# Performance work log

Measured on AMD Instinct MI355X. Metric: run time of the kernel, lower is better.

The kernel has to match this reference:

```python
import jax
import jax.numpy as jnp
from jax import lax
import numpy as np

D_MODEL = 1024
BATCH = 2
SEQ = 8192
DEPTH = 2

MIX_WIDTH = D_MODEL // 2
N_BRANCH = 3
NORM_EPS = 1e-6

SGU_GROUPS = 4
SGU_CHUNK = 128
SGU_WIDTH = MIX_WIDTH
SGU_GROUP_DIM = SGU_WIDTH // SGU_GROUPS

SWA_HEADS = 8
SWA_KV_HEADS = 2
SWA_HEAD_DIM = MIX_WIDTH // SWA_HEADS
SWA_GROUP = SWA_HEADS // SWA_KV_HEADS
WINDOW = 128
ROPE_THETA = 500000.0
ROPE_DIM = SWA_HEAD_DIM // 4

DN_HEADS = 4
DN_HEAD_DIM = MIX_WIDTH // DN_HEADS
DN_CONV = 4
DN_CHUNK = 64

D_FF = ((8 * D_MODEL // 3 + 255) // 256) * 256

IN_WIDTHS = (SGU_WIDTH, SGU_WIDTH,
             SWA_HEADS * SWA_HEAD_DIM, SWA_KV_HEADS * SWA_HEAD_DIM, SWA_KV_HEADS * SWA_HEAD_DIM,
             3 * MIX_WIDTH, MIX_WIDTH, DN_HEADS, DN_HEADS,
             N_BRANCH * D_MODEL)
IN_COLS = sum(IN_WIDTHS)


def rmsnorm(x, g):
    xf = x.astype(jnp.float32)
    y = xf * lax.rsqrt(jnp.mean(xf * xf, axis=-1, keepdims=True) + NORM_EPS)
    return (y * g.astype(jnp.float32)).astype(x.dtype)


def layernorm(x, g, b):
    xf = x.astype(jnp.float32)
    xc = xf - jnp.mean(xf, axis=-1, keepdims=True)
    y = xc * lax.rsqrt(jnp.mean(xc * xc, axis=-1, keepdims=True) + NORM_EPS)
    return (y * g.astype(jnp.float32) + b.astype(jnp.float32)).astype(x.dtype)


def l2norm(x):
    return x * lax.rsqrt(jnp.sum(x * x, axis=-1, keepdims=True) + NORM_EPS)


def split_columns(t):
    parts, start = [], 0
    for w in IN_WIDTHS:
        parts.append(t[..., start:start + w])
        start += w
    return parts


def rotary_tables(positions):
    inv_freq = ROPE_THETA ** (-jnp.arange(0, ROPE_DIM, 2, dtype=jnp.float32) / ROPE_DIM)
    ang = positions.astype(jnp.float32)[..., None] * inv_freq
    return jnp.cos(ang)[:, :, None, :], jnp.sin(ang)[:, :, None, :]


def apply_partial_rope(x, cos, sin):
    half = ROPE_DIM // 2
    x1, x2, rest = x[..., :half], x[..., half:ROPE_DIM], x[..., ROPE_DIM:]
    c, s = cos.astype(x.dtype), sin.astype(x.dtype)
    return jnp.concatenate([x1 * c - x2 * s, x2 * c + x1 * s, rest], axis=-1)


def spatial_gating(u, v, ln_g, ln_b, w_s, b_s):
    B_, S_ = u.shape[:2]
    nc = S_ // SGU_CHUNK
    vn = layernorm(v, ln_g, ln_b).reshape(B_, nc, SGU_CHUNK, SGU_GROUPS, SGU_GROUP_DIM)
    causal = jnp.tril(jnp.ones((SGU_CHUNK, SGU_CHUNK), dtype=bool))
    w_causal = jnp.where(causal, w_s, 0.0).astype(vn.dtype)
    mixed = jnp.einsum('gts,bnsgc->bntgc', w_causal, vn) + b_s.T.astype(vn.dtype)[None, None, :, :, None]
    return u * mixed.reshape(B_, S_, SGU_WIDTH)


def sliding_window_attention(q, k, v, sinks, cos, sin):
    B_, S_ = q.shape[:2]
    nc = S_ // WINDOW
    q = apply_partial_rope(q, cos, sin) * (SWA_HEAD_DIM ** -0.5)
    k = apply_partial_rope(k, cos, sin)
    qb = q.reshape(B_, nc, WINDOW, SWA_KV_HEADS, SWA_GROUP, SWA_HEAD_DIM)

    def band(t):
        cur = t.reshape(B_, nc, WINDOW, SWA_KV_HEADS, SWA_HEAD_DIM)
        prev = jnp.concatenate([jnp.zeros_like(cur[:, :1]), cur[:, :-1]], axis=1)
        return jnp.concatenate([prev, cur], axis=2)

    kb, vb = band(k), band(v)
    logits = jnp.einsum('bnqkgd,bnskd->bnkgqs', qb, kb).astype(jnp.float32)
    qi = jnp.arange(WINDOW)[:, None]
    sj = jnp.arange(2 * WINDOW)[None, :]
    diff = qi + WINDOW - sj
    in_band = (diff >= 0) & (diff < WINDOW)
    valid = (jnp.arange(nc) > 0)[:, None, None] | (sj >= WINDOW)[None]
    mask = in_band[None] & valid
    logits = jnp.where(mask[None, :, None, None], logits, -jnp.inf)
    sink = jnp.broadcast_to(sinks.astype(jnp.float32).reshape(1, 1, SWA_KV_HEADS, SWA_GROUP, 1, 1),
                            logits.shape[:-1] + (1,))
    probs = jax.nn.softmax(jnp.concatenate([logits, sink], axis=-1), axis=-1)[..., :-1]
    out = jnp.einsum('bnkgqs,bnskd->bnqkgd', probs.astype(vb.dtype), vb)
    return out.reshape(B_, S_, SWA_HEADS * SWA_HEAD_DIM)


def causal_short_conv(x, w):
    S_ = x.shape[1]
    xp = jnp.pad(x, ((0, 0), (DN_CONV - 1, 0), (0, 0)))
    out = xp[:, 0:S_] * w[0]
    for i in range(1, DN_CONV):
        out = out + xp[:, i:i + S_] * w[i]
    return jax.nn.silu(out)


def gated_deltanet(qkv, z, beta_logit, a_logit, conv_w, a_log, dt_bias, norm_g):
    B_, S_ = qkv.shape[:2]
    in_dtype = qkv.dtype
    nt = S_ // DN_CHUNK
    H, hd, C = DN_HEADS, DN_HEAD_DIM, DN_CHUNK
    qkv = causal_short_conv(qkv, conv_w).astype(jnp.float32)
    q = l2norm(qkv[..., :MIX_WIDTH].reshape(B_, S_, H, hd)) * (hd ** -0.5)
    k = l2norm(qkv[..., MIX_WIDTH:2 * MIX_WIDTH].reshape(B_, S_, H, hd))
    v = qkv[..., 2 * MIX_WIDTH:].reshape(B_, S_, H, hd)
    beta = jax.nn.sigmoid(beta_logit.astype(jnp.float32))
    g = -jnp.exp(a_log.astype(jnp.float32)) * jax.nn.softplus(a_logit.astype(jnp.float32) + dt_bias.astype(jnp.float32))

    def to_chunks(t):
        t = t.reshape((B_, nt, C) + t.shape[2:])
        return jnp.swapaxes(jnp.swapaxes(t, 0, 1), 2, 3)

    q, k, v, beta, g = to_chunks(q), to_chunks(k), to_chunks(v), to_chunks(beta), to_chunks(g)
    gc = jnp.cumsum(g, axis=-1)
    tril = jnp.tril(jnp.ones((C, C), dtype=bool))
    strict = jnp.tril(jnp.ones((C, C), dtype=bool), -1)
    decay = jnp.exp(jnp.where(tril, gc[..., :, None] - gc[..., None, :], -jnp.inf))
    k_beta = k * beta[..., None]
    lower = jnp.where(strict, jnp.einsum('nbhid,nbhjd->nbhij', k_beta, k) * decay, 0.0)
    a_mat = lower + jnp.eye(C, dtype=jnp.float32)
    rhs = jnp.concatenate([v * beta[..., None], k_beta * jnp.exp(gc)[..., None]], axis=-1)
    sol = lax.linalg.triangular_solve(a_mat, rhs, left_side=True, lower=True, unit_diagonal=True)
    u_c, w_c = sol[..., :hd], sol[..., hd:]
    attn = jnp.einsum('nbhid,nbhjd->nbhij', q, k) * decay
    q_dec = q * jnp.exp(gc)[..., None]
    k_dec = k * jnp.exp(gc[..., -1:] - gc)[..., None]
    c_dec = jnp.exp(gc[..., -1])

    def step(state, xs):
        qd, wc, uc, at, kd, cd = xs
        v_new = uc - jnp.einsum('bhcd,bhde->bhce', wc, state)
        o_c = jnp.einsum('bhcd,bhde->bhce', qd, state) + jnp.einsum('bhij,bhje->bhie', at, v_new)
        state = state * cd[..., None, None] + jnp.einsum('bhcd,bhce->bhde', kd, v_new)
        return state, o_c

    state0 = jnp.zeros((B_, H, hd, hd), dtype=jnp.float32)
    _, o = lax.scan(step, state0, (q_dec, w_c, u_c, attn, k_dec, c_dec))
    o = jnp.swapaxes(jnp.swapaxes(o, 0, 1), 2, 3).reshape(B_, S_, H, hd)
    o = rmsnorm(o, norm_g) * jax.nn.silu(z.astype(jnp.float32).reshape(B_, S_, H, hd))
    return o.reshape(B_, S_, MIX_WIDTH).astype(in_dtype)


def setup_inputs(seed: int = 0) -> dict:
    key = jax.random.key(seed)
    ks = jax.random.split(key, 20)
    f32 = jnp.float32

    def nrm(k, shape, scale):
        return jax.random.normal(k, shape, dtype=f32) * scale

    dt = jnp.exp(jax.random.uniform(ks[11], (DEPTH, DN_HEADS), dtype=f32,
                                    minval=np.log(1e-3), maxval=np.log(1e-1)))
    return {
        'x': nrm(ks[0], (BATCH, SEQ, D_MODEL), 1.0),
        'positions': jnp.broadcast_to(jnp.arange(SEQ, dtype=jnp.int32), (BATCH, SEQ)),
        'attn_norm': 1.0 + nrm(ks[1], (DEPTH, D_MODEL), 0.02),
        'w_in': nrm(ks[2], (DEPTH, D_MODEL, IN_COLS), D_MODEL ** -0.5),
        'sgu_ln_g': 1.0 + nrm(ks[3], (DEPTH, SGU_WIDTH), 0.02),
        'sgu_ln_b': nrm(ks[4], (DEPTH, SGU_WIDTH), 0.02),
        'sgu_w': nrm(ks[5], (DEPTH, SGU_GROUPS, SGU_CHUNK, SGU_CHUNK), SGU_CHUNK ** -0.5),
        'sgu_b': 1.0 + nrm(ks[6], (DEPTH, SGU_GROUPS, SGU_CHUNK), 0.02),
        'attn_sinks': nrm(ks[7], (DEPTH, SWA_HEADS), 0.5),
        'dn_conv_w': nrm(ks[8], (DEPTH, DN_CONV, 3 * MIX_WIDTH), DN_CONV ** -0.5),
        'dn_a_log': jnp.log(jax.random.uniform(ks[9], (DEPTH, DN_HEADS), dtype=f32, minval=1.0, maxval=16.0)),
        'dn_dt_bias': dt + jnp.log(-jnp.expm1(-dt)),
        'dn_norm': 1.0 + nrm(ks[10], (DEPTH, DN_HEAD_DIM), 0.02),
        'w_branch': nrm(ks[12], (DEPTH, N_BRANCH, MIX_WIDTH, D_MODEL), MIX_WIDTH ** -0.5),
        'w_out': nrm(ks[13], (DEPTH, D_MODEL, D_MODEL), D_MODEL ** -0.5),
        'ffn_norm': 1.0 + nrm(ks[14], (DEPTH, D_MODEL), 0.02),
        'w_gate_up': nrm(ks[15], (DEPTH, D_MODEL, 2 * D_FF), D_MODEL ** -0.5),
        'w_down': nrm(ks[16], (DEPTH, D_FF, D_MODEL), D_FF ** -0.5),
        'final_norm': 1.0 + nrm(ks[17], (D_MODEL,), 0.02),
    }


def reference(x, positions, attn_norm, w_in, sgu_ln_g, sgu_ln_b, sgu_w, sgu_b, attn_sinks,
              dn_conv_w, dn_a_log, dn_dt_bias, dn_norm, w_branch, w_out, ffn_norm,
              w_gate_up, w_down, final_norm):
    B_, S_ = x.shape[:2]
    cos, sin = rotary_tables(positions)
    for layer in range(DEPTH):
        h = rmsnorm(x, attn_norm[layer])
        proj = jnp.einsum('bsd,dc->bsc', h, w_in[layer])
        u_a, v_a, q_b, k_b, v_b, qkv_c, z_c, beta_c, a_c, gate_pre = split_columns(proj)
        out_a = spatial_gating(jax.nn.gelu(u_a), jax.nn.gelu(v_a), sgu_ln_g[layer], sgu_ln_b[layer],
                               sgu_w[layer], sgu_b[layer])
        out_b = sliding_window_attention(q_b.reshape(B_, S_, SWA_HEADS, SWA_HEAD_DIM),
                                         k_b.reshape(B_, S_, SWA_KV_HEADS, SWA_HEAD_DIM),
                                         v_b.reshape(B_, S_, SWA_KV_HEADS, SWA_HEAD_DIM),
                                         attn_sinks[layer], cos, sin)
        out_c = gated_deltanet(qkv_c, z_c, beta_c, a_c, dn_conv_w[layer], dn_a_log[layer],
                               dn_dt_bias[layer], dn_norm[layer])
        branches = jnp.stack([out_a, out_b, out_c], axis=0)
        branch_d = jnp.einsum('nbsc,ncd->nbsd', branches, w_branch[layer])
        gates = jax.nn.sigmoid(gate_pre.reshape(B_, S_, N_BRANCH, D_MODEL))
        merged = jnp.einsum('bsnd,nbsd->bsd', gates, branch_d)
        x = x + jnp.einsum('bsd,de->bse', merged, w_out[layer])
        h2 = rmsnorm(x, ffn_norm[layer])
        gu = jnp.einsum('bsd,df->bsf', h2, w_gate_up[layer])
        x = x + jnp.einsum('bsf,fd->bsd', jax.nn.silu(gu[..., :D_FF]) * gu[..., D_FF:], w_down[layer])
    return rmsnorm(x, final_norm)
```

## Files before the change

kernel.hip:

```cpp
#include <hip/hip_runtime.h>
#include <hip/hip_cooperative_groups.h>
#include <cstdio>
#include <cstdint>
namespace cg = cooperative_groups;
namespace pg8 {
#define PG8_LAS __attribute__((address_space(3)))
typedef unsigned short bf16_t;
typedef short bf16x8 __attribute__((ext_vector_type(8)));
typedef float f32x4 __attribute__((ext_vector_type(4)));
typedef unsigned u32x4 __attribute__((ext_vector_type(4)));
constexpr int BM = 256, BK = 64, HALF = 128, HTB = HALF * BK * 2  , STAGE_BYTES = 8 * HTB, NXCD = 8, WGM = 8;

__host__ __device__ __forceinline__ int lds_byte(int r, int c) { const int st = (r >> 4) * 2 + (c >> 5), rr = r & 15, cc = c & 31, ob = rr * 64 + cc * 2; return st * 1024 + (ob ^ (((ob >> 9) & 1) << 5)); }
__host__ __device__ __forceinline__ void stage_rc(int b, int& R, int& C) { const int st = b / 1024, sb = b % 1024, swz = sb ^ (((sb >> 9) & 1) << 5); R = (st >> 1) * 16 + swz / 64; C = (st & 1) * 32 + (swz % 64) / 2; }
__host__ __device__ __forceinline__ int perm32(int rho) { const int n = rho >> 4, i = rho & 15; return 8 * (i >> 2) + 4 * n + (i & 3); }

struct Unit { int pm, pn, idx; };
struct Gemm { const bf16_t* A; const bf16_t* Bt; int M, N, K; };

struct StaticOrder {
    int nM, nN, nwg, G, c;
    __host__ __device__ void init(int M, int N, int G_, int c_) { nM = M / BM; nN = N / BM; nwg = nM * nN; G = G_; c = c_; }
    __host__ __device__ bool next(int i, Unit& u) const {
        const long L = (long)i * G + c; if (L >= nwg) return false;
        int wgid = (int)L; { const int q = nwg / NXCD, r = nwg % NXCD, xcd = wgid % NXCD, off = wgid / NXCD; wgid = (xcd < r ? xcd * (q + 1) : r * (q + 1) + (xcd - r) * q) + off; }
        const int nig = WGM * nN, gid = wgid / nig, fm = gid * WGM, gsz = (nM - fm) < WGM ? (nM - fm) : WGM;
        u.pm = fm + ((wgid % nig) % gsz); u.pn = (wgid % nig) / gsz; u.idx = i; return true;
    }
    __device__ __forceinline__ void a_ready(const Unit&) const {}
    __device__ __forceinline__ void done(const Unit&) const {}
};

typedef float f32x2 __attribute__((ext_vector_type(2)));
typedef __bf16 bf16v2 __attribute__((ext_vector_type(2)));
typedef unsigned u32x2 __attribute__((ext_vector_type(2)));
__device__ __forceinline__ unsigned pk2(float lo, float hi) { f32x2 v = {lo, hi}; bf16v2 r = __builtin_convertvector(v, bf16v2); return __builtin_bit_cast(unsigned, r); }
__device__ __forceinline__ float bflo(unsigned w) { return __uint_as_float(w << 16); }
__device__ __forceinline__ float bfhi(unsigned w) { return __uint_as_float(w & 0xffff0000u); }
__device__ __forceinline__ float fast_sigmoid(float x) { return __builtin_amdgcn_rcpf(1.0f + __expf(-x)); }
__device__ __forceinline__ float gelu_tanh(float x) { const float u = 1.5957691216f * (x + 0.044715f * x * x * x); return x * fast_sigmoid(u); }
constexpr float NORM_EPS = 1e-6f;
__device__ __forceinline__ float row_rstd(const float* rowsq, int row) {
    const f32x4* p = (const f32x4*)(rowsq + (size_t)row * 16); const f32x4 a = p[0], b = p[1], c = p[2], d = p[3];
    const float s = ((a.x + a.y) + (a.z + a.w)) + ((b.x + b.y) + (b.z + b.w)) + ((c.x + c.y) + (c.z + c.w)) + ((d.x + d.y) + (d.z + d.w));
    return __builtin_amdgcn_rsqf(s * (1.0f / 1024.0f) + NORM_EPS);
}
constexpr int LRS_OFF = STAGE_BYTES, LRS_MAX_UNITS = 8;
template <class Sched> __device__ __forceinline__ void prep_rstd(PG8_LAS unsigned char* lds, const Sched& S, const float* rowsq) {
    PG8_LAS float* t = (PG8_LAS float*)(lds + LRS_OFF); Unit u;
#pragma unroll 1
    for (int i = 0; i < LRS_MAX_UNITS; ++i) { if (!S.next(i, u)) break; if (threadIdx.x < 256) t[i * 256 + threadIdx.x] = row_rstd(rowsq, u.pm * BM + threadIdx.x); asm volatile("" ::: "memory"); }
    __syncthreads();
}
struct EpiProj {
    static constexpr bool PERM = true, AFTER_DRAIN = false;
    bf16_t *uv, *qkvb, *qkvc, *z; const PG8_LAS float* lrs;
    __device__ __forceinline__ void operator()(const f32x4 (&acc)[2][2][4][2], const Unit& u, int wr, int wc, int fr, int fq) const {
        const int pn = u.pn; bf16_t* base; int ldc, colt; bool act = false;
        if (pn < 4) { base = uv; ldc = 1024; colt = pn * 256; act = true; }
        else if (pn < 7) { base = qkvb; ldc = 768; colt = (pn - 4) * 256; }
        else if (pn < 13) { base = qkvc; ldc = 1536; colt = (pn - 7) * 256; }
        else { base = z; ldc = 512; colt = (pn - 13) * 256; }
        const int row0 = u.pm * BM + wr * 64 + fr, col0 = colt + wc * 32 + 8 * fq;
#pragma unroll
        for (int ai = 0; ai < 2; ++ai)
#pragma unroll
            for (int m = 0; m < 4; ++m) { const int row = row0 + ai * HALF + m * 16; const float rs = lrs[u.idx * 256 + (row - u.pm * BM)]; bf16_t* rowp = base + (size_t)row * ldc + col0;
#pragma unroll
                for (int bj = 0; bj < 2; ++bj) { f32x4 v0 = acc[ai][bj][m][0] * rs, v1 = acc[ai][bj][m][1] * rs;
                    if (act) {
#pragma unroll
                        for (int j = 0; j < 4; ++j) { v0[j] = gelu_tanh(v0[j]); v1[j] = gelu_tanh(v1[j]); } }
                    u32x4 w; w.x = pk2(v0[0], v0[1]); w.y = pk2(v0[2], v0[3]); w.z = pk2(v1[0], v1[1]); w.w = pk2(v1[2], v1[3]);
                    *(u32x4*)(rowp + bj * HALF) = w; } }
    }
};
struct EpiSig {
    static constexpr bool PERM = true, AFTER_DRAIN = false;
    bf16_t* sig; const PG8_LAS float* lrs;
    __device__ __forceinline__ void operator()(const f32x4 (&acc)[2][2][4][2], const Unit& u, int wr, int wc, int fr, int fq) const {
        const int row0 = u.pm * BM + wr * 64 + fr, col0 = u.pn * BM + wc * 32 + 8 * fq;
#pragma unroll
        for (int ai = 0; ai < 2; ++ai)
#pragma unroll
            for (int m = 0; m < 4; ++m) { const int row = row0 + ai * HALF + m * 16; const float rs = lrs[u.idx * 256 + (row - u.pm * BM)]; bf16_t* rowp = sig + (size_t)row * 1024 + col0;
#pragma unroll
                for (int bj = 0; bj < 2; ++bj) { f32x4 v0 = acc[ai][bj][m][0] * rs, v1 = acc[ai][bj][m][1] * rs;
#pragma unroll
                    for (int j = 0; j < 4; ++j) { v0[j] = fast_sigmoid(v0[j]); v1[j] = fast_sigmoid(v1[j]); }
                    u32x4 w; w.x = pk2(v0[0], v0[1]); w.y = pk2(v0[2], v0[3]); w.z = pk2(v1[0], v1[1]); w.w = pk2(v1[2], v1[3]);
                    *(u32x4*)(rowp + bj * HALF) = w; } }
    }
};
template <int MODE> struct EpiMerge {
    static constexpr bool PERM = true, AFTER_DRAIN = false;
    bf16_t* sig; float* mf;
    __device__ __forceinline__ void operator()(const f32x4 (&acc)[2][2][4][2], const Unit& u, int wr, int wc, int fr, int fq) const {
        const int row0 = u.pm * BM + wr * 64 + fr, col0 = u.pn * BM + wc * 32 + 8 * fq;
#pragma unroll
        for (int ai = 0; ai < 2; ++ai)
#pragma unroll
            for (int m = 0; m < 4; ++m) { const size_t off = (size_t)(row0 + ai * HALF + m * 16) * 1024 + col0;
#pragma unroll
                for (int bj = 0; bj < 2; ++bj) { const u32x4 s = *(const u32x4*)(sig + off + bj * HALF);
                    f32x4 v0 = acc[ai][bj][m][0], v1 = acc[ai][bj][m][1];
                    v0[0] *= bflo(s.x); v0[1] *= bfhi(s.x); v0[2] *= bflo(s.y); v0[3] *= bfhi(s.y); v1[0] *= bflo(s.z); v1[1] *= bfhi(s.z); v1[2] *= bflo(s.w); v1[3] *= bfhi(s.w);
                    float* mp = mf + off + bj * HALF;
                    if (MODE >= 1) { v0 += *(const f32x4*)mp; v1 += *(const f32x4*)(mp + 4); }
                    if (MODE <= 1) { *(f32x4*)mp = v0; *(f32x4*)(mp + 4) = v1; }
                    else { u32x4 w; w.x = pk2(v0[0], v0[1]); w.y = pk2(v0[2], v0[3]); w.z = pk2(v1[0], v1[1]); w.w = pk2(v1[2], v1[3]); *(u32x4*)(sig + off + bj * HALF) = w; } } }
    }
};
template <bool F32OUT> struct EpiResid {
    static constexpr bool PERM = true, AFTER_DRAIN = false;
    bf16_t* xb; float* rowsq; float* xout;
    __device__ __forceinline__ void operator()(const f32x4 (&acc)[2][2][4][2], const Unit& u, int wr, int wc, int fr, int fq) const {
        const int row0 = u.pm * BM + wr * 64 + fr, col0 = u.pn * BM + wc * 32 + 8 * fq;
#pragma unroll
        for (int ai = 0; ai < 2; ++ai)
#pragma unroll
            for (int m = 0; m < 4; ++m) { const int row = row0 + ai * HALF + m * 16; const size_t off = (size_t)row * 1024 + col0; float ss = 0.f;
#pragma unroll
                for (int bj = 0; bj < 2; ++bj) { const u32x4 xo = *(const u32x4*)(xb + off + bj * HALF);
                    f32x4 v0 = acc[ai][bj][m][0], v1 = acc[ai][bj][m][1];
                    v0[0] += bflo(xo.x); v0[1] += bfhi(xo.x); v0[2] += bflo(xo.y); v0[3] += bfhi(xo.y); v1[0] += bflo(xo.z); v1[1] += bfhi(xo.z); v1[2] += bflo(xo.w); v1[3] += bfhi(xo.w);
                    if (F32OUT) { *(f32x4*)(xout + off + bj * HALF) = v0; *(f32x4*)(xout + off + bj * HALF + 4) = v1; }
                    else { u32x4 w; w.x = pk2(v0[0], v0[1]); w.y = pk2(v0[2], v0[3]); w.z = pk2(v1[0], v1[1]); w.w = pk2(v1[2], v1[3]); *(u32x4*)(xb + off + bj * HALF) = w; }
                    ss += ((v0[0] * v0[0] + v0[1] * v0[1]) + (v0[2] * v0[2] + v0[3] * v0[3])) + ((v1[0] * v1[0] + v1[1] * v1[1]) + (v1[2] * v1[2] + v1[3] * v1[3])); }
                ss += __shfl_xor(ss, 16); ss += __shfl_xor(ss, 32);
                if (fq == 0) rowsq[(size_t)row * 16 + u.pn * 4 + wc] = ss; }
    }
};
struct EpiGU {
    static constexpr bool PERM = true, AFTER_DRAIN = false;
    bf16_t* hid; const PG8_LAS float* lrs;
    __device__ __forceinline__ void operator()(const f32x4 (&acc)[2][2][4][2], const Unit& u, int wr, int wc, int fr, int fq) const {
        const int row0 = u.pm * BM + wr * 64 + fr, col0 = u.pn * HALF + wc * 32 + 8 * fq;
#pragma unroll
        for (int ai = 0; ai < 2; ++ai)
#pragma unroll
            for (int m = 0; m < 4; ++m) { const int row = row0 + ai * HALF + m * 16; const float rs = lrs[u.idx * 256 + (row - u.pm * BM)];
                float o[8];
#pragma unroll
// ... 102 lines not shown
        for (int a = 0; a < 2; ++a)
#pragma unroll
            for (int b = 0; b < 2; ++b)
#pragma unroll
                for (int m = 0; m < 4; ++m)
#pragma unroll
                    for (int n = 0; n < 2; ++n) acc[a][b][m][n] = (f32x4){0.f, 0.f, 0.f, 0.f};
        cur = nxt; cA = nA; cB = nB; ++ui;
        if constexpr (ALIGN_EPI) { if (wr == 1) PG8_BAR; }
    }
    PG8_WAIT_V(0);
    if constexpr (!ALIGN_EPI) { if (wr == 0) PG8_BAR; }
    PG8_BAR;
    if constexpr (Epi::AFTER_DRAIN) { E.fused(acc, cur, wr, wc, fr, fq, lds, wid, lane); S.done(cur); }
#undef PG8_SA
#undef PG8_SB
#undef PG8_STAGE
#undef PG8_LDA
#undef PG8_LDB
#undef PG8_MMA
#undef PG8_WAIT_V
#undef PG8_WAIT_L
#undef PG8_BAR
#undef PG8_SCHED
}
}

#ifndef USE_CG_SYNC
#define USE_CG_SYNC 0
#endif
constexpr int NWAVES = 8, NTHR = 512;
constexpr int TT = 16384, SEQ = 8192, DM = 1024, DEPTH = 2, INC = 6920, DFF = 2816;
constexpr int C_QKVC = 1792, C_BETA = 3840, C_GATE = 3848;
constexpr int NMIX = 3840;
constexpr size_t MiB = 1u << 20, KiB = 1u << 10;
constexpr size_t WS_CTL = 0, CTL_ZERO_BYTES = 64 * KiB;
constexpr size_t WS_ROWSQ = 1 * MiB;
constexpr size_t WS_BA = 2 * MiB;
constexpr size_t WS_CD = 2 * MiB + 512 * KiB;
constexpr size_t WS_WBA = WS_CD + 64 * KiB;
constexpr size_t WS_SGUW = 2 * MiB + 768 * KiB;
constexpr size_t WS_WIN = 3 * MiB;
constexpr size_t WS_WG = WS_WIN + 3840 * 1024 * 2;
constexpr size_t WS_WBR = WS_WG + 3072 * 1024 * 2;
constexpr size_t WS_WOUT = WS_WBR + 3 * 1024 * 512 * 2;
constexpr size_t WS_XB = 22 * MiB;
constexpr size_t WS_UV = 54 * MiB;
constexpr size_t WS_QKVB = 86 * MiB;
constexpr size_t WS_WGU = WS_QKVB;
constexpr size_t WS_WDN = WS_QKVB + 5632 * 1024 * 2;
constexpr size_t WS_QKVC = 110 * MiB;
constexpr size_t WS_BR = WS_QKVC;
constexpr size_t WS_Z = 158 * MiB;
constexpr size_t WS_DN = 174 * MiB;
constexpr size_t WS_HID = 110 * MiB;
constexpr size_t WS_END = 246 * MiB;
static_assert(WS_WOUT + 1024 * 1024 * 2 <= WS_XB && WS_WDN + 1024 * 2816 * 2 <= WS_QKVC && WS_HID + (size_t)TT * DFF * 2 <= WS_END && WS_DN + 1024 * 72 * KiB <= WS_END, "ws map");
constexpr int DN_TASK_BYTES = 73728, DN_OFF_W = 0, DN_OFF_QD = 16384, DN_OFF_AT = 32768, DN_OFF_KD = 40960, DN_OFF_U = 57344;
constexpr int LDS_BYTES = 163840, MISC_OFF = LDS_BYTES - 256;

#define LAS __attribute__((address_space(3)))
typedef unsigned short bf16;
typedef float f32x4 __attribute__((ext_vector_type(4)));
typedef float f32x16 __attribute__((ext_vector_type(16)));
typedef short bf16x8 __attribute__((ext_vector_type(8)));
typedef unsigned u32x4 __attribute__((ext_vector_type(4)));
typedef unsigned u32x2 __attribute__((ext_vector_type(2)));
using pg8::pk2; using pg8::bflo; using pg8::bfhi; using pg8::fast_sigmoid; using pg8::NORM_EPS;
#define MFMA32(a, b, c) __builtin_amdgcn_mfma_f32_32x32x16_bf16((a), (b), (c), 0, 0, 0)
__device__ __forceinline__ int crow(int reg, int h) { return (reg & 3) + 8 * (reg >> 2) + 4 * h; }
__device__ __forceinline__ bf16x8 pack_step(const f32x16& x, int s) {
    u32x4 p; p.x = pk2(x[8 * s], x[8 * s + 1]); p.y = pk2(x[8 * s + 2], x[8 * s + 3]); p.z = pk2(x[8 * s + 4], x[8 * s + 5]); p.w = pk2(x[8 * s + 6], x[8 * s + 7]);
    return __builtin_bit_cast(bf16x8, p);
}
__device__ __forceinline__ float wave_sum(float v) {
#pragma unroll
// ... 15 lines not shown
    const int nblk = N / 64, kb = item / nblk, nb = item % nblk, k0 = 64 * kb, n0 = 64 * nb, r4 = lane >> 4, c4 = lane & 15;
    f32x4 v[16];
#pragma unroll
    for (int i = 0; i < 16; ++i) v[i] = *(const f32x4*)(W + (size_t)(k0 + 4 * i + r4) * ldw + ncol0 + n0 + 4 * c4);
    if (kscale) {
#pragma unroll
        for (int i = 0; i < 16; ++i) v[i] = v[i] * kscale[k0 + 4 * i + r4]; }
#pragma unroll
    for (int i = 0; i < 16; ++i) { const int r = 4 * i + r4; *(LAS f32x4*)(scr + r * 68 + ((4 * c4 + 4 * (r >> 3)) & 63)) = v[i]; }
    asm volatile("s_waitcnt lgkmcnt(0)" ::: "memory");
    const int kc = lane & 7, nn = lane >> 3;
#pragma unroll
    for (int j = 0; j < 8; ++j) { const int n = nn + 8 * j; const LAS float* sp = scr + (8 * kc) * 68 + ((n + 4 * kc) & 63);
        u32x4 o; o.x = pk2(sp[0 * 68], sp[1 * 68]); o.y = pk2(sp[2 * 68], sp[3 * 68]); o.z = pk2(sp[4 * 68], sp[5 * 68]); o.w = pk2(sp[6 * 68], sp[7 * 68]);
        const int gn = n0 + n; int dr = gn;
        if (MAP == 1) { const int f = gn < DFF ? gn : gn - DFF; dr = (f >> 7) * 256 + (gn < DFF ? 0 : 128) + (f & 127); }
        *(u32x4*)(WT + (size_t)dr * K + k0 + 8 * kc) = o; }
    asm volatile("s_waitcnt lgkmcnt(0)" ::: "memory");
}
__device__ __forceinline__ void p0_attn_weights(const Frame& F, const Params& P, int l) {
    LAS float* scr = (LAS float*)(F.lds + F.wave * TR_SCR);
    const int gw = F.vb * NWAVES + F.wave, NGW = F.G * NWAVES;
    const float* win = P.w_in + (size_t)l * DM * INC; const float* an = P.attn_norm + l * DM;
    constexpr int I_MIX = 16 * (NMIX / 64), I_G = 16 * (3072 / 64), I_BR = 8 * 16, I_O = 16 * 16, NIT = I_MIX + I_G + 3 * I_BR + I_O;
#pragma unroll 1
    for (int it = gw; it < NIT; it += NGW) {
        int r = it;
        if (r < I_MIX) { transpose_item<0>(win, INC, 0, DM, NMIX, an, (bf16*)(P.ws + WS_WIN), scr, r, F.lane); continue; } r -= I_MIX;
        if (r < I_G) { transpose_item<0>(win, INC, C_GATE, DM, 3072, an, (bf16*)(P.ws + WS_WG), scr, r, F.lane); continue; } r -= I_G;
        if (r < 3 * I_BR) { const int n = r / I_BR; transpose_item<0>(P.w_branch + ((size_t)l * 3 + n) * 512 * 1024, 1024, 0, 512, 1024, nullptr, (bf16*)(P.ws + WS_WBR) + (size_t)n * 1024 * 512, scr, r % I_BR, F.lane); continue; } r -= 3 * I_BR;
        transpose_item<0>(P.w_out + (size_t)l * DM * DM, DM, 0, DM, DM, nullptr, (bf16*)(P.ws + WS_WOUT), scr, r, F.lane);
    }
    const int gt = F.vb * NTHR + F.tid, NGT = F.G * NTHR;
    float* wba = (float*)(P.ws + WS_WBA);
    for (int i = gt; i < 8 * DM; i += NGT) { const int c = i >> 10, k = i & 1023; wba[i] = win[(size_t)k * INC + C_BETA + c] * an[k]; }
    bf16* sw = (bf16*)(P.ws + WS_SGUW); const float* sgw = P.sgu_w + (size_t)l * 4 * 128 * 128;
    for (int i = gt; i < 4 * 128 * 128 / 2; i += NGT) { const int e = 2 * i, s = e & 127, t = (e >> 7) & 127; const float a = s <= t ? sgw[e] : 0.f, b = (s + 1) <= t ? sgw[e + 1] : 0.f; ((unsigned*)sw)[i] = pk2(a, b); }
}
__device__ __forceinline__ void p0_ffn_weights(const Frame& F, const Params& P, int l) {
    LAS float* scr = (LAS float*)(F.lds + F.wave * TR_SCR);
    const int gw = F.vb * NWAVES + F.wave, NGW = F.G * NWAVES;
    constexpr int I_GU = 16 * (2 * DFF / 64), I_DN = (DFF / 64) * 16, NIT = I_GU + I_DN;
#pragma unroll 1
    for (int it = gw; it < NIT; it += NGW) {
        if (it < I_GU) transpose_item<1>(P.w_gate_up + (size_t)l * DM * 2 * DFF, 2 * DFF, 0, DM, 2 * DFF, P.ffn_norm + l * DM, (bf16*)(P.ws + WS_WGU), scr, it, F.lane);
        else transpose_item<0>(P.w_down + (size_t)l * DFF * DM, DM, 0, DFF, DM, nullptr, (bf16*)(P.ws + WS_WDN), scr, it - I_GU, F.lane);
    }
}
__device__ __forceinline__ void p0_input(const Frame& F, const Params& P) {
    const int gw = F.vb * NWAVES + F.wave, NGW = F.G * NWAVES;
    bf16* xb = (bf16*)(P.ws + WS_XB); float* rowsq = (float*)(P.ws + WS_ROWSQ);
    for (int m = gw; m < TT; m += NGW) {
        const f32x4* xr = (const f32x4*)(P.x + (size_t)m * DM) + F.lane; float s = 0.f;
        unsigned long long* o8 = (unsigned long long*)(xb + (size_t)m * DM) + F.lane;
#pragma unroll
        for (int j = 0; j < 4; ++j) { const f32x4 v = xr[64 * j]; s += (v.x * v.x + v.y * v.y) + (v.z * v.z + v.w * v.w); o8[64 * j] = (unsigned long long)pk2(v.x, v.y) | ((unsigned long long)pk2(v.z, v.w) << 32); }
        s = wave_sum(s);
        if (F.lane < 16) rowsq[(size_t)m * 16 + F.lane] = F.lane == 0 ? s : 0.f;
    }
}
__device__ __forceinline__ void p1_ba(const Frame& F, const Params& P) {
    const int gw = F.vb * NWAVES + F.wave, NGW = F.G * NWAVES;
    const float* wba = (const float*)(P.ws + WS_WBA); const bf16* xb = (const bf16*)(P.ws + WS_XB); const float* rowsq = (const float*)(P.ws + WS_ROWSQ); float* ba = (float*)(P.ws + WS_BA);
    f32x4 wb[8][4];
#pragma unroll
    for (int c = 0; c < 8; ++c)
#pragma unroll
        for (int j = 0; j < 2; ++j) { const f32x4* p = (const f32x4*)(wba + c * DM + F.lane * 8 + 512 * j); wb[c][2 * j] = p[0]; wb[c][2 * j + 1] = p[1]; }
    for (int m = gw; m < TT; m += NGW) {
        float xv[16];
#pragma unroll
        for (int j = 0; j < 2; ++j) { const u32x4 w = *(const u32x4*)(xb + (size_t)m * DM + F.lane * 8 + 512 * j);
            xv[8 * j + 0] = bflo(w.x); xv[8 * j + 1] = bfhi(w.x); xv[8 * j + 2] = bflo(w.y); xv[8 * j + 3] = bfhi(w.y); xv[8 * j + 4] = bflo(w.z); xv[8 * j + 5] = bfhi(w.z); xv[8 * j + 6] = bflo(w.w); xv[8 * j + 7] = bfhi(w.w); }
        float sq = F.lane < 16 ? rowsq[(size_t)m * 16 + F.lane] : 0.f; sq = wave_sum(sq);
        const float rs = __builtin_amdgcn_rsqf(sq * (1.0f / 1024.0f) + NORM_EPS);
        float mine = 0.f;
#pragma unroll
        for (int c = 0; c < 8; ++c) { float d = 0.f;
#pragma unroll
            for (int q = 0; q < 4; ++q) d += (xv[4 * q] * wb[c][q].x + xv[4 * q + 1] * wb[c][q].y) + (xv[4 * q + 2] * wb[c][q].z + xv[4 * q + 3] * wb[c][q].w);
            d = wave_sum(d); if (F.lane == c) mine = d; }
        if (F.lane < 8) ba[(size_t)m * 8 + F.lane] = mine * rs;
    }
}

__device__ __forceinline__ void sgu_task(const Frame& F, const Params& P, int l, int task) {
    const int g = task & 3, cb = task >> 2, m0 = cb * 128;
    const bf16* uv = (const bf16*)(P.ws + WS_UV); bf16* bra = (bf16*)(P.ws + WS_BR);
    LAS bf16* vnT = (LAS bf16*)F.lds;
    const int r = F.tid >> 2, qq = F.tid & 3;
    { const bf16* vrow = uv + (size_t)(m0 + r) * 1024 + 512 + qq * 128; float s = 0.f, s2 = 0.f;
#pragma unroll
      for (int j = 0; j < 16; ++j) { const u32x4 w = *(const u32x4*)(vrow + 8 * j); const float a0 = bflo(w.x), a1 = bfhi(w.x), a2 = bflo(w.y), a3 = bfhi(w.y), a4 = bflo(w.z), a5 = bfhi(w.z), a6 = bflo(w.w), a7 = bfhi(w.w);
          s += ((a0 + a1) + (a2 + a3)) + ((a4 + a5) + (a6 + a7)); s2 += ((a0 * a0 + a1 * a1) + (a2 * a2 + a3 * a3)) + ((a4 * a4 + a5 * a5) + (a6 * a6 + a7 * a7)); }
      s += __shfl_xor(s, 1); s += __shfl_xor(s, 2); s2 += __shfl_xor(s2, 1); s2 += __shfl_xor(s2, 2);
      const float mean = s * (1.f / 512.f); float var = s2 * (1.f / 512.f) - mean * mean; var = var > 0.f ? var : 0.f; const float rstd = __builtin_amdgcn_rsqf(var + NORM_EPS);
      const bf16* vg = uv + (size_t)(m0 + r) * 1024 + 512 + g * 128 + qq * 32; const float* lg = P.sgu_ln_g + l * 512 + g * 128 + qq * 32; const float* lb = P.sgu_ln_b + l * 512 + g * 128 + qq * 32;
#pragma unroll
      for (int j = 0; j < 4; ++j) { const u32x4 w = *(const u32x4*)(vg + 8 * j); const float a[8] = {bflo(w.x), bfhi(w.x), bflo(w.y), bfhi(w.y), bflo(w.z), bfhi(w.z), bflo(w.w), bfhi(w.w)};
#pragma unroll
          for (int i = 0; i < 8; ++i) { const int c = qq * 32 + 8 * j + i; const float y = (a[i] - mean) * rstd * lg[8 * j + i] + lb[8 * j + i]; vnT[c * 136 + r] = (bf16)(pk2(y, 0.f) & 0xffffu); } }
    }
    __syncthreads();
    const int lr = F.lane & 31, h = F.lane >> 5, ct = F.wave >> 1;
    const bf16* sw = (const bf16*)(P.ws + WS_SGUW) + (size_t)g * 128 * 128;
#pragma unroll
    for (int t2 = 0; t2 < 2; ++t2) { const int tt = 2 * (F.wave & 1) + t2; f32x16 acc = zero16();
        for (int ks = 0; ks < 2 * (tt + 1); ++ks) {
            const bf16x8 a = *(const LAS bf16x8*)(vnT + (32 * ct + lr) * 136 + 16 * ks + 8 * h);
            const bf16x8 b = *(const bf16x8*)(sw + (size_t)(32 * tt + lr) * 128 + 16 * ks + 8 * h);
            acc = MFMA32(a, b, acc); }
        const int t = 32 * tt + lr; const float bias = P.sgu_b[l * 512 + g * 128 + t];
#pragma unroll
        for (int gq = 0; gq < 4; ++gq) { const int c0 = 32 * ct + 8 * gq + 4 * h; const u32x2 uu = *(const u32x2*)(uv + (size_t)(m0 + t) * 1024 + g * 128 + c0);
            u32x2 o; o.x = pk2(bflo(uu.x) * (acc[4 * gq] + bias), bfhi(uu.x) * (acc[4 * gq + 1] + bias)); o.y = pk2(bflo(uu.y) * (acc[4 * gq + 2] + bias), bfhi(uu.y) * (acc[4 * gq + 3] + bias));
            *(u32x2*)(bra + (size_t)(m0 + t) * 512 + g * 128 + c0) = o; } }
    __syncthreads();
}
// ... 61 lines not shown
        const float inv = 1.0f / sum;
        f32x16 o[2] = {zero16(), zero16()};
#pragma unroll
        for (int k5 = 0; k5 < 5; ++k5)
#pragma unroll
            for (int s2 = 0; s2 < 2; ++s2) { const bf16x8 pb = pack_step(sc[k5], s2);
#pragma unroll
                for (int dt = 0; dt < 2; ++dt) { const bf16x8 a = *(const LAS bf16x8*)(VT + (32 * dt + lr) * 264 + 32 * (qt + k5) + 16 * s2 + 8 * h); o[dt] = MFMA32(a, pb, o[dt]); } }
        bf16* orow = brb + (size_t)(m0 + qi) * 512 + (kvh * 4 + g) * 64;
#pragma unroll
        for (int dt = 0; dt < 2; ++dt)
#pragma unroll
            for (int gq = 0; gq < 4; ++gq) { u32x2 w; w.x = pk2(o[dt][4 * gq] * inv, o[dt][4 * gq + 1] * inv); w.y = pk2(o[dt][4 * gq + 2] * inv, o[dt][4 * gq + 3] * inv);
                *(u32x2*)(orow + 32 * dt + 8 * gq + 4 * h) = w; }
    }
    __syncthreads();
}

__device__ __forceinline__ void dn_pre_task(const Frame& F, const Params& P, int l, int task) {
    const int hd = task & 3, cbn = task >> 2, b = cbn >> 7, n = cbn & 127, m0 = cbn * 64;
    const bf16* qkvc = (const bf16*)(P.ws + WS_QKVC); const float* ba = (const float*)(P.ws + WS_BA);
    unsigned char* outb = P.ws + WS_DN + (size_t)task * DN_TASK_BYTES;
    LAS bf16* qs = (LAS bf16*)F.lds;
    LAS bf16* ks = (LAS bf16*)(F.lds + 17408);
    LAS bf16* kT = (LAS bf16*)(F.lds + 34816);
    LAS bf16* vT = (LAS bf16*)(F.lds + 53248);
    LAS float* Lm = (LAS float*)(F.lds + 71680);
    LAS bf16* Tm = (LAS bf16*)(F.lds + 89088);
    LAS float* tg = (LAS float*)(F.lds + 98304);
    LAS float *tgc = tg + 64, *tbeta = tg + 128, *teg = tg + 192, *ted = tg + 256, *tsb = tg + 320;
    const int lr = F.lane & 31, h = F.lane >> 5;
    { const int t = F.tid >> 3, seg = F.tid & 7, c0 = seg * 16; const int row = m0 + t;
      const float beta = fast_sigmoid(ba[(size_t)row * 8 + hd]); const float xa = ba[(size_t)row * 8 + 4 + hd] + P.dt_bias[l * 4 + hd];
      const float sp = xa > 20.f ? xa : log1pf(__expf(xa)); const float gt = -__expf(P.a_log[l * 4 + hd]) * sp;
      if (seg == 0) { tg[t] = gt; tbeta[t] = beta; }
#pragma unroll
      for (int part = 0; part < 3; ++part) { const int col0 = part * 512 + hd * 128 + c0; float acc[16];
#pragma unroll
          for (int i = 0; i < 16; ++i) acc[i] = 0.f;
#pragma unroll
          for (int tap = 0; tap < 4; ++tap) { const int sr = n * 64 + t - 3 + tap; if (sr >= 0) {
              const bf16* src = qkvc + (size_t)(b * SEQ + sr) * 1536 + col0; const u32x4 w1 = *(const u32x4*)src, w2 = *(const u32x4*)(src + 8);
              const float xv[16] = {bflo(w1.x), bfhi(w1.x), bflo(w1.y), bfhi(w1.y), bflo(w1.z), bfhi(w1.z), bflo(w1.w), bfhi(w1.w), bflo(w2.x), bfhi(w2.x), bflo(w2.y), bfhi(w2.y), bflo(w2.z), bfhi(w2.z), bflo(w2.w), bfhi(w2.w)};
              const f32x4* cw = (const f32x4*)(P.conv_w + ((size_t)l * 4 + tap) * 1536 + col0);
#pragma unroll
              for (int q = 0; q < 4; ++q) { const f32x4 w = cw[q]; acc[4 * q] += xv[4 * q] * w.x; acc[4 * q + 1] += xv[4 * q + 1] * w.y; acc[4 * q + 2] += xv[4 * q + 2] * w.z; acc[4 * q + 3] += xv[4 * q + 3] * w.w; } } }
          float ss = 0.f;
#pragma unroll
          for (int i = 0; i < 16; ++i) { acc[i] = acc[i] * fast_sigmoid(acc[i]); ss += acc[i] * acc[i]; }
          if (part < 2) { ss += __shfl_xor(ss, 1); ss += __shfl_xor(ss, 2); ss += __shfl_xor(ss, 4); const float rn = __builtin_amdgcn_rsqf(ss + NORM_EPS) * (part == 0 ? 0.08838834764831845f : 1.0f);
#pragma unroll
              for (int i = 0; i < 16; ++i) acc[i] *= rn; }
          else {
#pragma unroll
              for (int i = 0; i < 16; ++i) acc[i] *= beta; }
          unsigned pk[8];
#pragma unroll
          for (int i = 0; i < 8; ++i) pk[i] = pk2(acc[2 * i], acc[2 * i + 1]);
          if (part < 2) { LAS bf16* dst = (part == 0 ? qs : ks) + t * 136 + c0; *(LAS u32x4*)dst = (u32x4){pk[0], pk[1], pk[2], pk[3]}; *(LAS u32x4*)(dst + 8) = (u32x4){pk[4], pk[5], pk[6], pk[7]}; }
          if (part >= 1) { LAS bf16* dT = part == 1 ? kT : vT;
#pragma unroll
              for (int i = 0; i < 8; ++i) { dT[(c0 + 2 * i) * 72 + t] = (bf16)(pk[i] & 0xffffu); dT[(c0 + 2 * i + 1) * 72 + t] = (bf16)(pk[i] >> 16); } }
      }
    }
    __syncthreads();
    if (F.wave == 0) { float x = tg[F.lane];
#pragma unroll
// ... 222 lines not shown
        const unsigned old = xb_add(&bar[XB_XSUB(b.x)], 1u);
        const unsigned gen = old / nloc;
        if (old + 1u == (gen + 1u) * nloc) {
            __builtin_amdgcn_fence(__ATOMIC_RELEASE, "agent");
            asm volatile("s_waitcnt vmcnt(0)" ::: "memory");
            const unsigned og = xb_add(&bar[XB_TOP], 1u);
            const unsigned tg = og / nx;
            if (og + 1u == (tg + 1u) * nx) xb_add(&bar[XB_TOPGEN], 1u);
            else XB_SPIN(xb_ld(&bar[XB_TOPGEN]) == tg, bar);
            __builtin_amdgcn_fence(__ATOMIC_ACQUIRE, "agent");
            xb_add(&bar[XB_XGEN(b.x)], 1u);
            asm volatile("s_waitcnt vmcnt(0)" ::: "memory");
        } else {
            XB_SPIN(xb_ld(&bar[XB_XGEN(b.x)]) == gen, bar);
            __builtin_amdgcn_fence(__ATOMIC_ACQUIRE, "agent");
            asm volatile("s_waitcnt vmcnt(0)" ::: "memory");
        }
    }
    __syncthreads();
}

constexpr int PH_PER_LAYER = 9, N_PHASES = DEPTH * PH_PER_LAYER + 1;
__device__ __forceinline__ void run_phase(const Frame& F0, const Params& P0, int ph, int sub = 0) {
    Frame F = F0; Params P = P0; asm volatile("" : "+v"(F.tid)); F.lane = F.tid & 63; F.wave = __builtin_amdgcn_readfirstlane(F.tid >> 6);
    { size_t zoff = 0; asm volatile("" : "+s"(zoff)); P.ws = P0.ws + zoff; }
    const int l = ph / PH_PER_LAYER, k = ph % PH_PER_LAYER;
    unsigned char* ws = P.ws; const float* rowsq = (const float*)(ws + WS_ROWSQ); const LAS float* lrs = (const LAS float*)(F.lds + pg8::LRS_OFF);
    if (ph == N_PHASES - 1) { final_norm(F, P); return; }
#ifdef ONLY_K
    if (k != ONLY_K) return;
#endif
    switch (k) {
    case 0: p0_attn_weights(F, P, l); if (l == 0) p0_input(F, P); break;
    case 1: { p1_ba(F, P); __syncthreads();
        pg8::Gemm g{(const pg8::bf16_t*)(ws + WS_XB), (const pg8::bf16_t*)(ws + WS_WIN), TT, NMIX, DM}; pg8::StaticOrder S; S.init(TT, NMIX, F.G, (int)blockIdx.x);
        pg8::EpiProj E{(pg8::bf16_t*)(ws + WS_UV), (pg8::bf16_t*)(ws + WS_QKVB), (pg8::bf16_t*)(ws + WS_QKVC), (pg8::bf16_t*)(ws + WS_Z), lrs};
        pg8::prep_rstd(F.lds, S, rowsq);
        pg8::gemm_phase<pg8::EpiProj, pg8::StaticOrder, true, true>(F.lds, g, S, E); } break;
    case 2: for (int t = F.vb; t < 1024; t += F.G) dn_pre_task(F, P, l, t); break;
    case 3: { const int sb = (int)blockIdx.x; if (sb < 8) { if (!(sub & 2)) dn_scan(F, P, sb, (sub & 16) != 0); }
              else if (!(sub & 1)) { const int nb = F.G - 8; for (int t = sb - 8; t < 768; t += nb) { if (t < 256) { if (!(sub & 4)) swa_task(F, P, l, t); } else if (!(sub & 8)) sgu_task(F, P, l, t - 256); } } } break;
    case 4: for (int t = F.vb; t < 1024; t += F.G) dn_out_task(F, P, l, t); p0_ffn_weights(F, P, l); break;
    case 5: {
#pragma unroll 1
        for (int n = 0; n < 3; ++n) {
            { pg8::Gemm g{(const pg8::bf16_t*)(ws + WS_XB), (const pg8::bf16_t*)(ws + WS_WG) + (size_t)n * 1024 * 1024, TT, DM, DM}; pg8::StaticOrder S; S.init(TT, DM, F.G, (int)blockIdx.x);
              pg8::EpiSig E{(pg8::bf16_t*)(ws + WS_UV), lrs}; if (n == 0) pg8::prep_rstd(F.lds, S, rowsq); pg8::gemm_phase<pg8::EpiSig, pg8::StaticOrder, true, true>(F.lds, g, S, E); }
            __syncthreads();
            { pg8::Gemm g{(const pg8::bf16_t*)(ws + WS_BR) + (size_t)n * TT * 512, (const pg8::bf16_t*)(ws + WS_WBR) + (size_t)n * 1024 * 512, TT, DM, 512}; pg8::StaticOrder S; S.init(TT, DM, F.G, (int)blockIdx.x);
              if (n == 0) { pg8::EpiMerge<0> E{(pg8::bf16_t*)(ws + WS_UV), (float*)(ws + WS_DN)}; pg8::gemm_phase<pg8::EpiMerge<0>, pg8::StaticOrder, true, true>(F.lds, g, S, E); }
              else if (n == 1) { pg8::EpiMerge<1> E{(pg8::bf16_t*)(ws + WS_UV), (float*)(ws + WS_DN)}; pg8::gemm_phase<pg8::EpiMerge<1>, pg8::StaticOrder, true, true>(F.lds, g, S, E); }
              else { pg8::EpiMerge<2> E{(pg8::bf16_t*)(ws + WS_UV), (float*)(ws + WS_DN)}; pg8::gemm_phase<pg8::EpiMerge<2>, pg8::StaticOrder, true, true>(F.lds, g, S, E); } }
            __syncthreads();
        } } break;
    case 6: { pg8::Gemm g{(const pg8::bf16_t*)(ws + WS_UV), (const pg8::bf16_t*)(ws + WS_WOUT), TT, DM, DM}; pg8::StaticOrder S; S.init(TT, DM, F.G, (int)blockIdx.x);
        pg8::EpiResid<false> E{(pg8::bf16_t*)(ws + WS_XB), (float*)(ws + WS_ROWSQ), nullptr}; pg8::gemm_phase<pg8::EpiResid<false>, pg8::StaticOrder, true, true>(F.lds, g, S, E); } break;
    case 7: { pg8::Gemm g{(const pg8::bf16_t*)(ws + WS_XB), (const pg8::bf16_t*)(ws + WS_WGU), TT, 2 * DFF, DM}; pg8::StaticOrder S; S.init(TT, 2 * DFF, F.G, (int)blockIdx.x);
        pg8::EpiGU E{(pg8::bf16_t*)(ws + WS_HID), lrs}; pg8::prep_rstd(F.lds, S, rowsq); pg8::gemm_phase<pg8::EpiGU, pg8::StaticOrder, true, true>(F.lds, g, S, E); } break;
    case 8: { pg8::Gemm g{(const pg8::bf16_t*)(ws + WS_HID), (const pg8::bf16_t*)(ws + WS_WDN), TT, DM, DFF}; pg8::StaticOrder S; S.init(TT, DM, F.G, (int)blockIdx.x);
        if (l < DEPTH - 1) { pg8::EpiResid<false> E{(pg8::bf16_t*)(ws + WS_XB), (float*)(ws + WS_ROWSQ), nullptr}; pg8::gemm_phase<pg8::EpiResid<false>, pg8::StaticOrder, true, true>(F.lds, g, S, E); }
        else { pg8::EpiResid<true> E{(pg8::bf16_t*)(ws + WS_XB), (float*)(ws + WS_ROWSQ), P.out}; pg8::gemm_phase<pg8::EpiResid<true>, pg8::StaticOrder, true, true>(F.lds, g, S, E); } } break;
    }
}

__global__ void __launch_bounds__(NTHR, 2) hgpm_fwd(Params P) {
    extern __shared__ __attribute__((aligned(16))) unsigned char lds_raw[];
    Frame F; F.lds = (LAS unsigned char*)lds_raw; F.tid = threadIdx.x; F.lane = F.tid & 63; F.wave = __builtin_amdgcn_readfirstlane(F.tid >> 6);
    F.G = gridDim.x; { const int bx = blockIdx.x; F.vb = (F.G % 8 == 0) ? (bx % 8) * (F.G / 8) + bx / 8 : bx; }
#if USE_CG_SYNC
    cg::grid_group grid = cg::this_grid();
#define GRID_SYNC() grid.sync()
#else
    volatile LAS unsigned* misc = (volatile LAS unsigned*)(F.lds + MISC_OFF);
    if (F.tid < 64) misc[F.tid] = 0u;
    __syncthreads();
    const XcdBarrier bar = xcd_barrier_post((unsigned*)(P.ws + WS_CTL) + 1024, misc + 8);
#define GRID_SYNC() xcd_barrier(bar)
#endif
    for (int ph = P.ph_lo; ph < P.ph_hi; ++ph) {
        run_phase(F, P, ph);
#ifdef DUPK
#ifndef DUPSUB
#define DUPSUB 0
#endif
        if (ph % PH_PER_LAYER == DUPK && ph != N_PHASES - 1 && (DUPK != 6 || ph < PH_PER_LAYER)) { GRID_SYNC(); run_phase(F, P, ph, DUPSUB); }
        if (DUPK == 23 && ph % PH_PER_LAYER == 3) { GRID_SYNC(); run_phase(F, P, ph - 1, 0); GRID_SYNC(); run_phase(F, P, ph, 0); }
#endif
        if (ph + 1 < P.ph_hi) GRID_SYNC();
// ... 38 lines not shown
```

Measured before the change: 2.323 ms.

## Fold beta/decay projection into input GEMM and store merge accumulator in bf16

```diff
diff --git a/kernel.hip b/kernel.hip
--- a/kernel.hip
+++ b/kernel.hip
@@ -54,9 +54,17 @@
 }
 struct EpiProj {
     static constexpr bool PERM = true, AFTER_DRAIN = false;
-    bf16_t *uv, *qkvb, *qkvc, *z; const PG8_LAS float* lrs;
+    bf16_t *uv, *qkvb, *qkvc, *z; const PG8_LAS float* lrs; float* ba;
     __device__ __forceinline__ void operator()(const f32x4 (&acc)[2][2][4][2], const Unit& u, int wr, int wc, int fr, int fq) const {
         const int pn = u.pn; bf16_t* base; int ldc, colt; bool act = false;
+        if (pn == 15) {
+            if (wc == 0 && fq == 0) {
+#pragma unroll
+                for (int ai = 0; ai < 2; ++ai)
+#pragma unroll
+                    for (int m = 0; m < 4; ++m) { const int rl = wr * 64 + fr + ai * HALF + m * 16; const float rs = lrs[u.idx * 256 + rl]; float* bp = ba + (size_t)(u.pm * BM + rl) * 8;
+                        *(f32x4*)bp = acc[ai][0][m][0] * rs; *(f32x4*)(bp + 4) = acc[ai][0][m][1] * rs; } }
+            return; }
         if (pn < 4) { base = uv; ldc = 1024; colt = pn * 256; act = true; }
         else if (pn < 7) { base = qkvb; ldc = 768; colt = (pn - 4) * 256; }
         else if (pn < 13) { base = qkvc; ldc = 1536; colt = (pn - 7) * 256; }
@@ -92,9 +100,9 @@
                     *(u32x4*)(rowp + bj * HALF) = w; } }
     }
 };
-template <int MODE> struct EpiMerge {
+template <bool ACCUM> struct EpiMerge {
     static constexpr bool PERM = true, AFTER_DRAIN = false;
-    bf16_t* sig; float* mf;
+    const bf16_t* sig; bf16_t* mg;
     __device__ __forceinline__ void operator()(const f32x4 (&acc)[2][2][4][2], const Unit& u, int wr, int wc, int fr, int fq) const {
         const int row0 = u.pm * BM + wr * 64 + fr, col0 = u.pn * BM + wc * 32 + 8 * fq;
 #pragma unroll
@@ -105,10 +113,9 @@
                 for (int bj = 0; bj < 2; ++bj) { const u32x4 s = *(const u32x4*)(sig + off + bj * HALF);
                     f32x4 v0 = acc[ai][bj][m][0], v1 = acc[ai][bj][m][1];
                     v0[0] *= bflo(s.x); v0[1] *= bfhi(s.x); v0[2] *= bflo(s.y); v0[3] *= bfhi(s.y); v1[0] *= bflo(s.z); v1[1] *= bfhi(s.z); v1[2] *= bflo(s.w); v1[3] *= bfhi(s.w);
-                    float* mp = mf + off + bj * HALF;
-                    if (MODE >= 1) { v0 += *(const f32x4*)mp; v1 += *(const f32x4*)(mp + 4); }
-                    if (MODE <= 1) { *(f32x4*)mp = v0; *(f32x4*)(mp + 4) = v1; }
-                    else { u32x4 w; w.x = pk2(v0[0], v0[1]); w.y = pk2(v0[2], v0[3]); w.z = pk2(v1[0], v1[1]); w.w = pk2(v1[2], v1[3]); *(u32x4*)(sig + off + bj * HALF) = w; } } }
+                    if (ACCUM) { const u32x4 o = *(const u32x4*)(mg + off + bj * HALF);
+                        v0[0] += bflo(o.x); v0[1] += bfhi(o.x); v0[2] += bflo(o.y); v0[3] += bfhi(o.y); v1[0] += bflo(o.z); v1[1] += bfhi(o.z); v1[2] += bflo(o.w); v1[3] += bfhi(o.w); }
+                    u32x4 w; w.x = pk2(v0[0], v0[1]); w.y = pk2(v0[2], v0[3]); w.z = pk2(v1[0], v1[1]); w.w = pk2(v1[2], v1[3]); *(u32x4*)(mg + off + bj * HALF) = w; } }
     }
 };
 template <bool F32OUT> struct EpiResid {
@@ -277,7 +284,7 @@
 constexpr int NWAVES = 8, NTHR = 512;
 constexpr int TT = 16384, SEQ = 8192, DM = 1024, DEPTH = 2, INC = 6920, DFF = 2816;
 constexpr int C_QKVC = 1792, C_BETA = 3840, C_GATE = 3848;
-constexpr int NMIX = 3840;
+constexpr int NMIX = 3840, NMIXP = 4096;
 constexpr size_t MiB = 1u << 20, KiB = 1u << 10;
 constexpr size_t WS_CTL = 0, CTL_ZERO_BYTES = 64 * KiB;
 constexpr size_t WS_ROWSQ = 1 * MiB;
@@ -286,7 +293,7 @@
 constexpr size_t WS_WBA = WS_CD + 64 * KiB;
 constexpr size_t WS_SGUW = 2 * MiB + 768 * KiB;
 constexpr size_t WS_WIN = 3 * MiB;
-constexpr size_t WS_WG = WS_WIN + 3840 * 1024 * 2;
+constexpr size_t WS_WG = WS_WIN + 4096 * 1024 * 2;
 constexpr size_t WS_WBR = WS_WG + 3072 * 1024 * 2;
 constexpr size_t WS_WOUT = WS_WBR + 3 * 1024 * 512 * 2;
 constexpr size_t WS_XB = 22 * MiB;
@@ -368,8 +375,9 @@
         transpose_item<0>(P.w_out + (size_t)l * DM * DM, DM, 0, DM, DM, nullptr, (bf16*)(P.ws + WS_WOUT), scr, r, F.lane);
     }
     const int gt = F.vb * NTHR + F.tid, NGT = F.G * NTHR;
-    float* wba = (float*)(P.ws + WS_WBA);
-    for (int i = gt; i < 8 * DM; i += NGT) { const int c = i >> 10, k = i & 1023; wba[i] = win[(size_t)k * INC + C_BETA + c] * an[k]; }
+    bf16* wpad = (bf16*)(P.ws + WS_WIN) + (size_t)NMIX * DM;
+    for (int i = gt; i < 8 * DM; i += NGT) { const int c = i >> 10, k = i & 1023; wpad[i] = (bf16)(pk2(win[(size_t)k * INC + C_BETA + c] * an[k], 0.f) & 0xffffu); }
+    for (int i = gt; i < 248 * DM / 8; i += NGT) ((u32x4*)(wpad + 8 * DM))[i] = (u32x4){0u, 0u, 0u, 0u};
     bf16* sw = (bf16*)(P.ws + WS_SGUW); const float* sgw = P.sgu_w + (size_t)l * 4 * 128 * 128;
     for (int i = gt; i < 4 * 128 * 128 / 2; i += NGT) { const int e = 2 * i, s = e & 127, t = (e >> 7) & 127; const float a = s <= t ? sgw[e] : 0.f, b = (s + 1) <= t ? sgw[e + 1] : 0.f; ((unsigned*)sw)[i] = pk2(a, b); }
 }
@@ -395,31 +403,6 @@
         if (F.lane < 16) rowsq[(size_t)m * 16 + F.lane] = F.lane == 0 ? s : 0.f;
     }
 }
-__device__ __forceinline__ void p1_ba(const Frame& F, const Params& P) {
-    const int gw = F.vb * NWAVES + F.wave, NGW = F.G * NWAVES;
-    const float* wba = (const float*)(P.ws + WS_WBA); const bf16* xb = (const bf16*)(P.ws + WS_XB); const float* rowsq = (const float*)(P.ws + WS_ROWSQ); float* ba = (float*)(P.ws + WS_BA);
-    f32x4 wb[8][4];
-#pragma unroll
-    for (int c = 0; c < 8; ++c)
-#pragma unroll
-        for (int j = 0; j < 2; ++j) { const f32x4* p = (const f32x4*)(wba + c * DM + F.lane * 8 + 512 * j); wb[c][2 * j] = p[0]; wb[c][2 * j + 1] = p[1]; }
-    for (int m = gw; m < TT; m += NGW) {
-        float xv[16];
-#pragma unroll
-        for (int j = 0; j < 2; ++j) { const u32x4 w = *(const u32x4*)(xb + (size_t)m * DM + F.lane * 8 + 512 * j);
-            xv[8 * j + 0] = bflo(w.x); xv[8 * j + 1] = bfhi(w.x); xv[8 * j + 2] = bflo(w.y); xv[8 * j + 3] = bfhi(w.y); xv[8 * j + 4] = bflo(w.z); xv[8 * j + 5] = bfhi(w.z); xv[8 * j + 6] = bflo(w.w); xv[8 * j + 7] = bfhi(w.w); }
-        float sq = F.lane < 16 ? rowsq[(size_t)m * 16 + F.lane] : 0.f; sq = wave_sum(sq);
-        const float rs = __builtin_amdgcn_rsqf(sq * (1.0f / 1024.0f) + NORM_EPS);
-        float mine = 0.f;
-#pragma unroll
-        for (int c = 0; c < 8; ++c) { float d = 0.f;
-#pragma unroll
-            for (int q = 0; q < 4; ++q) d += (xv[4 * q] * wb[c][q].x + xv[4 * q + 1] * wb[c][q].y) + (xv[4 * q + 2] * wb[c][q].z + xv[4 * q + 3] * wb[c][q].w);
-            d = wave_sum(d); if (F.lane == c) mine = d; }
-        if (F.lane < 8) ba[(size_t)m * 8 + F.lane] = mine * rs;
-    }
-}
-
 __device__ __forceinline__ void sgu_task(const Frame& F, const Params& P, int l, int task) {
     const int g = task & 3, cb = task >> 2, m0 = cb * 128;
     const bf16* uv = (const bf16*)(P.ws + WS_UV); bf16* bra = (bf16*)(P.ws + WS_BR);
@@ -547,7 +530,7 @@
     const int lr = F.lane & 31, h = F.lane >> 5;
     { const int t = F.tid >> 3, seg = F.tid & 7, c0 = seg * 16; const int row = m0 + t;
       const float beta = fast_sigmoid(ba[(size_t)row * 8 + hd]); const float xa = ba[(size_t)row * 8 + 4 + hd] + P.dt_bias[l * 4 + hd];
-      const float sp = xa > 20.f ? xa : log1pf(__expf(xa)); const float gt = -__expf(P.a_log[l * 4 + hd]) * sp;
+      const float sp = fmaxf(xa, 0.f) + __logf(1.0f + __expf(-fabsf(xa))); const float gt = -__expf(P.a_log[l * 4 + hd]) * sp;
       if (seg == 0) { tg[t] = gt; tbeta[t] = beta; }
 #pragma unroll
       for (int part = 0; part < 3; ++part) { const int col0 = part * 512 + hd * 128 + c0; float acc[16];
@@ -836,9 +819,9 @@
 #endif
     switch (k) {
     case 0: p0_attn_weights(F, P, l); if (l == 0) p0_input(F, P); break;
-    case 1: { p1_ba(F, P); __syncthreads();
-        pg8::Gemm g{(const pg8::bf16_t*)(ws + WS_XB), (const pg8::bf16_t*)(ws + WS_WIN), TT, NMIX, DM}; pg8::StaticOrder S; S.init(TT, NMIX, F.G, (int)blockIdx.x);
-        pg8::EpiProj E{(pg8::bf16_t*)(ws + WS_UV), (pg8::bf16_t*)(ws + WS_QKVB), (pg8::bf16_t*)(ws + WS_QKVC), (pg8::bf16_t*)(ws + WS_Z), lrs};
+    case 1: {
+        pg8::Gemm g{(const pg8::bf16_t*)(ws + WS_XB), (const pg8::bf16_t*)(ws + WS_WIN), TT, NMIXP, DM}; pg8::StaticOrder S; S.init(TT, NMIXP, F.G, (int)blockIdx.x);
+        pg8::EpiProj E{(pg8::bf16_t*)(ws + WS_UV), (pg8::bf16_t*)(ws + WS_QKVB), (pg8::bf16_t*)(ws + WS_QKVC), (pg8::bf16_t*)(ws + WS_Z), lrs, (float*)(ws + WS_BA)};
         pg8::prep_rstd(F.lds, S, rowsq);
         pg8::gemm_phase<pg8::EpiProj, pg8::StaticOrder, true, true>(F.lds, g, S, E); } break;
     case 2: for (int t = F.vb; t < 1024; t += F.G) dn_pre_task(F, P, l, t); break;
@@ -852,12 +835,11 @@
               pg8::EpiSig E{(pg8::bf16_t*)(ws + WS_UV), lrs}; if (n == 0) pg8::prep_rstd(F.lds, S, rowsq); pg8::gemm_phase<pg8::EpiSig, pg8::StaticOrder, true, true>(F.lds, g, S, E); }
             __syncthreads();
             { pg8::Gemm g{(const pg8::bf16_t*)(ws + WS_BR) + (size_t)n * TT * 512, (const pg8::bf16_t*)(ws + WS_WBR) + (size_t)n * 1024 * 512, TT, DM, 512}; pg8::StaticOrder S; S.init(TT, DM, F.G, (int)blockIdx.x);
-              if (n == 0) { pg8::EpiMerge<0> E{(pg8::bf16_t*)(ws + WS_UV), (float*)(ws + WS_DN)}; pg8::gemm_phase<pg8::EpiMerge<0>, pg8::StaticOrder, true, true>(F.lds, g, S, E); }
-              else if (n == 1) { pg8::EpiMerge<1> E{(pg8::bf16_t*)(ws + WS_UV), (float*)(ws + WS_DN)}; pg8::gemm_phase<pg8::EpiMerge<1>, pg8::StaticOrder, true, true>(F.lds, g, S, E); }
-              else { pg8::EpiMerge<2> E{(pg8::bf16_t*)(ws + WS_UV), (float*)(ws + WS_DN)}; pg8::gemm_phase<pg8::EpiMerge<2>, pg8::StaticOrder, true, true>(F.lds, g, S, E); } }
+              if (n == 0) { pg8::EpiMerge<false> E{(const pg8::bf16_t*)(ws + WS_UV), (pg8::bf16_t*)(ws + WS_DN)}; pg8::gemm_phase<pg8::EpiMerge<false>, pg8::StaticOrder, true, true>(F.lds, g, S, E); }
+              else { pg8::EpiMerge<true> E{(const pg8::bf16_t*)(ws + WS_UV), (pg8::bf16_t*)(ws + WS_DN)}; pg8::gemm_phase<pg8::EpiMerge<true>, pg8::StaticOrder, true, true>(F.lds, g, S, E); } }
             __syncthreads();
         } } break;
-    case 6: { pg8::Gemm g{(const pg8::bf16_t*)(ws + WS_UV), (const pg8::bf16_t*)(ws + WS_WOUT), TT, DM, DM}; pg8::StaticOrder S; S.init(TT, DM, F.G, (int)blockIdx.x);
+    case 6: { pg8::Gemm g{(const pg8::bf16_t*)(ws + WS_DN), (const pg8::bf16_t*)(ws + WS_WOUT), TT, DM, DM}; pg8::StaticOrder S; S.init(TT, DM, F.G, (int)blockIdx.x);
         pg8::EpiResid<false> E{(pg8::bf16_t*)(ws + WS_XB), (float*)(ws + WS_ROWSQ), nullptr}; pg8::gemm_phase<pg8::EpiResid<false>, pg8::StaticOrder, true, true>(F.lds, g, S, E); } break;
     case 7: { pg8::Gemm g{(const pg8::bf16_t*)(ws + WS_XB), (const pg8::bf16_t*)(ws + WS_WGU), TT, 2 * DFF, DM}; pg8::StaticOrder S; S.init(TT, 2 * DFF, F.G, (int)blockIdx.x);
         pg8::EpiGU E{(pg8::bf16_t*)(ws + WS_HID), lrs}; pg8::prep_rstd(F.lds, S, rowsq); pg8::gemm_phase<pg8::EpiGU, pg8::StaticOrder, true, true>(F.lds, g, S, E); } break;
```

Result: faster. 2.245 ms (-3.3%).
